# Performance work log

Hardware: AMD Instinct MI355X
Metric: run time of the kernel (lower is better)

Reference implementation:

```python
import math
import jax, jax.numpy as jnp
from jax import lax

D_MODEL = 1024
BATCH = 2
SEQ = 16384
DEPTH = 1
DEC_BATCH = 16
DEC_SEQ = 16

CHUNK = 64
D_SSM = D_MODEL // 2
SSM_GROUP = 16
N_SSM_GROUPS = D_SSM // SSM_GROUP
SSM_STATE = 64
D_CONV = D_MODEL - D_SSM
CONV_WIDTH = 31
N_MEM = 256
MEM_HEADS = 4
MEM_HEAD_DIM = D_MODEL // MEM_HEADS
D_FF = 4 * D_MODEL
D_IN = D_SSM + 2 * D_CONV
DT_MIN = 1e-3
DT_MAX = 1e-1
LN_EPS = 1e-5
ALPHA = (2.0 * DEPTH) ** 0.25
BETA = (8.0 * DEPTH) ** -0.25


def layer_norm(x, g, b):
    xf = x.astype(jnp.float32)
    mu = jnp.mean(xf, axis=-1, keepdims=True)
    var = jnp.mean(jnp.square(xf - mu), axis=-1, keepdims=True)
    y = (xf - mu) * lax.rsqrt(var + LN_EPS) * g.astype(jnp.float32) + b.astype(jnp.float32)
    return y.astype(x.dtype)


def s5_discretize(a_re, a_im, log_dt, b_re, b_im):
    f32 = jnp.float32
    a_re = a_re.astype(f32)
    a_im = a_im.astype(f32)
    b_re = b_re.astype(f32)
    b_im = b_im.astype(f32)
    dt = jnp.exp(log_dt.astype(f32))[:, None]
    mag = jnp.exp(a_re * dt)
    ang = a_im * dt
    ab_re = mag * jnp.cos(ang)
    ab_im = mag * jnp.sin(ang)
    den = a_re * a_re + a_im * a_im
    p = ab_re - 1.0
    q = ab_im
    c_re = ((p * a_re + q * a_im) / den)[..., None]
    c_im = ((q * a_re - p * a_im) / den)[..., None]
    bb_re = c_re * b_re - c_im * b_im
    bb_im = c_re * b_im + c_im * b_re
    return ab_re, ab_im, bb_re, bb_im


def s5_block(h0_re, h0_im, u, ab_re, ab_im, bb_re, bb_im, c_re, c_im):
    bu_re = jnp.einsum("gnp,btgp->btgn", bb_re, u)
    bu_im = jnp.einsum("gnp,btgp->btgn", bb_im, u)
    a_re = jnp.broadcast_to(ab_re, bu_re.shape)
    a_im = jnp.broadcast_to(ab_im, bu_im.shape)

    def combine(e1, e2):
        a1r, a1i, b1r, b1i = e1
        a2r, a2i, b2r, b2i = e2
        return (a2r * a1r - a2i * a1i,
                a2r * a1i + a2i * a1r,
                a2r * b1r - a2i * b1i + b2r,
                a2r * b1i + a2i * b1r + b2i)

    pw_re, pw_im, hz_re, hz_im = lax.associative_scan(combine, (a_re, a_im, bu_re, bu_im), axis=1)
    h_re = hz_re + pw_re * h0_re[:, None] - pw_im * h0_im[:, None]
    h_im = hz_im + pw_re * h0_im[:, None] + pw_im * h0_re[:, None]
    y = (jnp.einsum("gpn,btgn->btgp", c_re, h_re)
         - jnp.einsum("gpn,btgn->btgp", c_im, h_im))
    return h_re[:, -1], h_im[:, -1], y


def s5_mixer(u, h0_re, h0_im, lw):
    f32 = jnp.float32
    bsz, t_len, _ = u.shape
    uf = u.astype(f32).reshape(bsz, t_len, N_SSM_GROUPS, SSM_GROUP)
    ab_re, ab_im, bb_re, bb_im = s5_discretize(lw["ssm_a_re"], lw["ssm_a_im"], lw["ssm_log_dt"],
                                               lw["ssm_b_re"], lw["ssm_b_im"])
    c_re = lw["ssm_c_re"].astype(f32)
    c_im = lw["ssm_c_im"].astype(f32)
    h0_re = h0_re.astype(f32)
    h0_im = h0_im.astype(f32)
    if t_len > CHUNK:
        n_blk = t_len // CHUNK
        ub = uf.reshape(bsz, n_blk, CHUNK, N_SSM_GROUPS, SSM_GROUP).transpose(1, 0, 2, 3, 4)

        def step(carry, u_blk):
            hr, hi = carry
            hr, hi, y_blk = s5_block(hr, hi, u_blk, ab_re, ab_im, bb_re, bb_im, c_re, c_im)
            return (hr, hi), y_blk

        (h_re, h_im), ys = lax.scan(step, (h0_re, h0_im), ub)
        y = ys.transpose(1, 0, 2, 3, 4).reshape(bsz, t_len, D_SSM)
    else:
        h_re, h_im, y = s5_block(h0_re, h0_im, uf, ab_re, ab_im, bb_re, bb_im, c_re, c_im)
        y = y.reshape(bsz, t_len, D_SSM)
    z = jax.nn.gelu(y + lw["ssm_d"].astype(f32) * u.astype(f32))
    out = z * jax.nn.sigmoid(z @ lw["glu_w"].astype(f32) + lw["glu_b"].astype(f32))
    return out.astype(u.dtype), h_re, h_im


def conv_mixer(pa, pg, conv_buf, lw):
    v = pa * jax.nn.sigmoid(pg)
    vp = jnp.concatenate([conv_buf.astype(v.dtype), v], axis=1)
    h = lax.conv_general_dilated(vp, lw["conv_w"][:, None, :].astype(v.dtype),
                                 window_strides=(1,), padding="VALID",
                                 dimension_numbers=("NWC", "WIO", "NWC"),
                                 feature_group_count=D_CONV)
    h = h + lw["conv_b"].astype(v.dtype)
    h = jax.nn.swish(layer_norm(h, lw["conv_ln_g"], lw["conv_ln_b"]))
    return h, vp[:, -(CONV_WIDTH - 1):]


def memory_kv(mem, w_k, w_v):
    bsz = mem.shape[0]
    k = (mem @ w_k).reshape(bsz, N_MEM, MEM_HEADS, MEM_HEAD_DIM)
    v = (mem @ w_v).reshape(bsz, N_MEM, MEM_HEADS, MEM_HEAD_DIM)
    return k, v


def memory_attend(x, mem_k, mem_v, w_q, w_o):
    bsz, t_len, _ = x.shape
    q = (x @ w_q).reshape(bsz, t_len, MEM_HEADS, MEM_HEAD_DIM)
    s = jnp.einsum("bthd,bmhd->bhtm", q, mem_k.astype(q.dtype),
                   preferred_element_type=jnp.float32) * (MEM_HEAD_DIM ** -0.5)
    p = jax.nn.softmax(s, axis=-1).astype(x.dtype)
    o = jnp.einsum("bhtm,bmhd->bthd", p, mem_v.astype(x.dtype)).reshape(bsz, t_len, D_MODEL)
    return o @ w_o


def encoder_layer(x, h0_re, h0_im, conv_buf, mem_k, mem_v, lw):
    proj = x @ lw["w_in"]
    u = proj[..., :D_SSM]
    pa = proj[..., D_SSM:D_SSM + D_CONV]
    pg = proj[..., D_SSM + D_CONV:]
    ya, h_re, h_im = s5_mixer(u, h0_re, h0_im, lw)
    yb, new_conv = conv_mixer(pa, pg, conv_buf, lw)
    mix = jnp.concatenate([ya, yb.astype(ya.dtype)], axis=-1) @ lw["w_out"]
    x = layer_norm(ALPHA * x + mix, lw["ln1_g"], lw["ln1_b"])
    att = memory_attend(x, mem_k, mem_v, lw["mem_w_q"], lw["mem_w_o"])
    x = layer_norm(ALPHA * x + att, lw["ln2_g"], lw["ln2_b"])
    hid = jnp.square(jax.nn.relu(x @ lw["mlp_w1"] + lw["mlp_b1"]))
    x = layer_norm(ALPHA * x + hid @ lw["mlp_w2"] + lw["mlp_b2"], lw["ln3_g"], lw["ln3_b"])
    return x, h_re, h_im, new_conv


def setup_inputs(seed: int = 0) -> dict:
    key = jax.random.key(seed)
    ks = jax.random.split(key, 40)
    f32 = jnp.float32
    nrm = lambda k, shape, s: (jax.random.normal(k, shape, f32) * s)
    L = DEPTH
    n_idx = jnp.arange(SSM_STATE, dtype=f32)
    inp = {}
    inp["x_prompt"] = nrm(ks[0], (BATCH, SEQ, D_MODEL), 1.0)
    inp["x_sample"] = nrm(ks[1], (DEC_BATCH, DEC_SEQ, D_MODEL), 1.0)
    inp["state_ssm_re"] = nrm(ks[2], (L, DEC_BATCH, N_SSM_GROUPS, SSM_STATE), 0.5)
    inp["state_ssm_im"] = nrm(ks[3], (L, DEC_BATCH, N_SSM_GROUPS, SSM_STATE), 0.5)
    inp["cache_conv"] = nrm(ks[4], (L, DEC_BATCH, CONV_WIDTH - 1, D_CONV), 1.0)
    inp["cache_mem_k"] = nrm(ks[5], (L, DEC_BATCH, N_MEM, MEM_HEADS, MEM_HEAD_DIM), 1.0)
    inp["cache_mem_v"] = nrm(ks[6], (L, DEC_BATCH, N_MEM, MEM_HEADS, MEM_HEAD_DIM), BETA)
    inp["mem_prompt"] = nrm(ks[7], (BATCH, N_MEM, D_MODEL), 1.0)
    inp["w_in"] = nrm(ks[8], (L, D_MODEL, D_IN), D_MODEL ** -0.5)
    inp["ssm_a_re"] = -0.5 + nrm(ks[9], (L, N_SSM_GROUPS, SSM_STATE), 0.01)
    inp["ssm_a_im"] = math.pi * n_idx + nrm(ks[10], (L, N_SSM_GROUPS, SSM_STATE), 0.01)
    inp["ssm_log_dt"] = jax.random.uniform(ks[11], (L, N_SSM_GROUPS), f32,
                                           minval=math.log(DT_MIN), maxval=math.log(DT_MAX))
    inp["ssm_b_re"] = nrm(ks[12], (L, N_SSM_GROUPS, SSM_STATE, SSM_GROUP), (2 * SSM_GROUP) ** -0.5)
    inp["ssm_b_im"] = nrm(ks[13], (L, N_SSM_GROUPS, SSM_STATE, SSM_GROUP), (2 * SSM_GROUP) ** -0.5)
    inp["ssm_c_re"] = nrm(ks[14], (L, N_SSM_GROUPS, SSM_GROUP, SSM_STATE), SSM_STATE ** -0.5)
    inp["ssm_c_im"] = nrm(ks[15], (L, N_SSM_GROUPS, SSM_GROUP, SSM_STATE), SSM_STATE ** -0.5)
    inp["ssm_d"] = nrm(ks[16], (L, D_SSM), 1.0)
    inp["glu_w"] = nrm(ks[17], (L, D_SSM, D_SSM), D_SSM ** -0.5)
    inp["glu_b"] = nrm(ks[18], (L, D_SSM), 0.01)
    inp["conv_w"] = nrm(ks[19], (L, CONV_WIDTH, D_CONV), CONV_WIDTH ** -0.5)
    inp["conv_b"] = nrm(ks[20], (L, D_CONV), 0.01)
    inp["conv_ln_g"] = 1.0 + nrm(ks[21], (L, D_CONV), 0.02)
    inp["conv_ln_b"] = nrm(ks[22], (L, D_CONV), 0.02)
    inp["w_out"] = nrm(ks[23], (L, D_MODEL, D_MODEL), BETA * D_MODEL ** -0.5)
    inp["ln1_g"] = 1.0 + nrm(ks[24], (L, D_MODEL), 0.02)
    inp["ln1_b"] = nrm(ks[25], (L, D_MODEL), 0.02)
    inp["mem_w_q"] = nrm(ks[26], (L, D_MODEL, D_MODEL), D_MODEL ** -0.5)
    inp["mem_w_k"] = nrm(ks[27], (L, D_MODEL, D_MODEL), D_MODEL ** -0.5)
    inp["mem_w_v"] = nrm(ks[28], (L, D_MODEL, D_MODEL), BETA * D_MODEL ** -0.5)
    inp["mem_w_o"] = nrm(ks[29], (L, D_MODEL, D_MODEL), BETA * D_MODEL ** -0.5)
    inp["ln2_g"] = 1.0 + nrm(ks[30], (L, D_MODEL), 0.02)
    inp["ln2_b"] = nrm(ks[31], (L, D_MODEL), 0.02)
    inp["mlp_w1"] = nrm(ks[32], (L, D_MODEL, D_FF), BETA * D_MODEL ** -0.5)
    inp["mlp_b1"] = nrm(ks[33], (L, D_FF), 0.01)
    inp["mlp_w2"] = nrm(ks[34], (L, D_FF, D_MODEL), BETA * D_FF ** -0.5)
    inp["mlp_b2"] = nrm(ks[35], (L, D_MODEL), 0.01)
    inp["ln3_g"] = 1.0 + nrm(ks[36], (L, D_MODEL), 0.02)
    inp["ln3_b"] = nrm(ks[37], (L, D_MODEL), 0.02)
# ... rest of the reference not shown
```

## Files before the change

### kernel.hip

```cpp
#include <hip/hip_runtime.h>
#include <hip/hip_cooperative_groups.h>
#include <cstdio>
#include <cstdint>
namespace cg = cooperative_groups;

#define LAS __attribute__((address_space(3)))
typedef unsigned short bf16_t;
typedef short bf16x8 __attribute__((ext_vector_type(8)));
typedef float f32x4 __attribute__((ext_vector_type(4)));
typedef float f32x2 __attribute__((ext_vector_type(2)));
typedef unsigned u32x4 __attribute__((ext_vector_type(4)));
typedef unsigned u32x2 __attribute__((ext_vector_type(2)));
typedef __bf16 bf16v2 __attribute__((ext_vector_type(2)));

constexpr int DM = 1024, SEQ = 16384, NB = 2, NP = NB * SEQ, NSB = 16, NST = 16, NS = NSB * NST, R = NP + NS, RPAD = R + 256;
constexpr int DSSM = 512, DCONV = 512, DIN = 1536, DFF = 4096, NMEM = 256, NH = 4, HD = 256, NG = 32, NSTATE = 64, CW = 31;
constexpr float ALPHA = 1.189207115002721f;
constexpr float LN_EPS = 1e-5f;
constexpr size_t O_Y = 0, O_SRP = (size_t)R * DM, O_SIP = O_SRP + 4096, O_CVP = O_SIP + 4096, O_MKP = O_CVP + 30720, O_MVP = O_MKP + 524288,
                 O_SRS = O_MVP + 524288, O_SIS = O_SRS + 32768, O_CVS = O_SIS + 32768;
constexpr size_t MiB = 1u << 20;
constexpr size_t WS_WIN = 1 * MiB, WS_GLU = 4 * MiB, WS_WOUT = 5 * MiB, WS_WQ = 7 * MiB, WS_WKV = 9 * MiB, WS_WO = 13 * MiB, WS_W1 = 15 * MiB, WS_W2 = 23 * MiB,
                 WS_SSMW = 460 * MiB  , WS_M1 = 33 * MiB  , WS_WST = 34 * MiB  , WS_MEMB = 35 * MiB  ,
                 WS_KB = 36 * MiB  , WS_VT = 45 * MiB  ;
// ... 486 lines not shown
        const float abr = mag * cs, abi = mag * sn, den = are * are + aim * aim, pp = abr - 1.f, q = abi;
        cfr[tid] = (pp * are + q * aim) / den; cfi[tid] = (q * are - pp * aim) / den;
        float xr = 1.f, xi = 0.f;
#pragma unroll
        for (int k = 0; k < 9; ++k) { pwr[k * 64 + tid] = xr; pwi[k * 64 + tid] = xi; const float nr = xr * abr - xi * abi, ni = xr * abi + xi * abr; xr = nr; xi = ni; }
        if (part == 0) ((f32x2*)(p.ws + WS_M1))[g * 64 + tid] = (f32x2){pwr[8 * 64 + tid], pwi[8 * 64 + tid]};
    }
    for (int e = tid; e < 1024; e += 512) { cre[e] = c_re[e]; cim[e] = c_im[e]; }
    __syncthreads();
    for (int e = tid; e < 1024; e += 512) { const int n = e >> 4; const float br = b_re[e], bi = b_im[e]; bbr[e] = cfr[n] * br - cfi[n] * bi; bbi[e] = cfr[n] * bi + cfi[n] * br; }
    __syncthreads();
    if (fa < 64 && fb > 32) {
        for (int e = tid; e < 2048; e += 512) { const int l = e >> 8, pch = (e >> 4) & 15, q = e & 15; float s = 0.f;
            for (int n = 0; n < 64; ++n) { const float cr = cre[pch * 64 + n], ci = cim[pch * 64 + n], ar = pwr[l * 64 + n], ai = pwi[l * 64 + n];
                const float zr = cr * ar - ci * ai, zi = cr * ai + ci * ar; s += zr * bbr[n * 16 + q] - zi * bbi[n * 16 + q]; }
            kc[e] = s; }
    }
    __syncthreads();
    bf16_t* dst = (bf16_t*)(p.ws + WS_SSMW) + (size_t)g * SSM_FRAG_ELEMS;
    for (int e = fa * 512 + tid; e < fb * 512; e += 512) {
        const int f = e >> 9, l = (e >> 3) & 63, ee = e & 7, lo = l & 15, gq = l >> 4; float v;
        if (f < 32) { const int i = f >> 2, ks = f & 3, np = 16 * i + lo, k = 32 * ks + 8 * gq + ee, sI = k >> 4, q = k & 15, n = np & 63;
            const float ar = pwr[(7 - sI) * 64 + n], ai = pwi[(7 - sI) * 64 + n], br = bbr[n * 16 + q], bi = bbi[n * 16 + q];
            v = (np < 64) ? (ar * br - ai * bi) : (ar * bi + ai * br); }
        else if (f < 64) { const int t = (f - 32) >> 2, ks = (f - 32) & 3, k = 32 * ks + 8 * gq + ee, sI = k >> 4, q = k & 15;
            v = (sI <= t) ? kc[(t - sI) * 256 + lo * 16 + q] : 0.f; }
        else { const int t = (f - 64) >> 2, kap = (f - 64) & 3, tile = (ee < 4) ? 2 * kap : 2 * kap + 1, np = 16 * tile + 4 * gq + (ee & 3), n = np & 63;
            const float cr = cre[lo * 64 + n], ci = cim[lo * 64 + n], ar = pwr[(t + 1) * 64 + n], ai = pwi[(t + 1) * 64 + n];
            v = (np < 64) ? (cr * ar - ci * ai) : -(cr * ai + ci * ar); }
        dst[e] = f2bf(v);
    }
}

__device__ __forceinline__ void p0_prologue(const Params& p, const Frame& F0) {
    const Frame F = fresh(F0);
    LAS float* scr = (LAS float*)(F.lds + F.wave * 16384);
    const int gw = F.vcu * 8 + F.wave, NGW = F.G * 8;
    bf16_t* Win_t = (bf16_t*)(p.ws + WS_WIN); bf16_t* Glu_t = (bf16_t*)(p.ws + WS_GLU); bf16_t* Wout_t = (bf16_t*)(p.ws + WS_WOUT); bf16_t* Wq_t = (bf16_t*)(p.ws + WS_WQ);
    bf16_t* Wkv_t = (bf16_t*)(p.ws + WS_WKV); bf16_t* Wo_t = (bf16_t*)(p.ws + WS_WO); bf16_t* W1_t = (bf16_t*)(p.ws + WS_W1); bf16_t* W2_t = (bf16_t*)(p.ws + WS_W2);
    bf16_t* Vt = (bf16_t*)(p.ws + WS_VT);
    constexpr int I_IN = 16 * 48, I_GLU = 8 * 16, I_SQ = 16 * 32, I_1 = 16 * 128, I_2 = 64 * 32, I_VT = 16 * 4 * 32;
    constexpr int NITEMS = I_IN + I_GLU + 5 * I_SQ + I_1 + I_2 + I_VT;
    for (int it = gw; it < NITEMS; it += NGW) {
        int r = it;
        if (r < I_IN) { const int kb = r / 48, nb = r % 48; transpose_item(p.in[8], DM, DIN, Win_t, DM, 64 * kb, 32 * nb, win_dest_row(32 * nb), scr, F.lane); continue; } r -= I_IN;
        if (r < I_GLU) { const int kb = r / 16, nb = r % 16; transpose_item(p.in[17], DSSM, DSSM, Glu_t, DSSM, 64 * kb, 32 * nb, 32 * nb, scr, F.lane); continue; } r -= I_GLU;
        if (r < 5 * I_SQ) { const int w = r / I_SQ, q = r % I_SQ, kb = q / 32, nb = q % 32;
            const float* src = w == 0 ? p.in[23] : w == 1 ? p.in[26] : w == 2 ? p.in[27] : w == 3 ? p.in[28] : p.in[29];
            bf16_t* dst = w == 0 ? Wout_t : w == 1 ? Wq_t : w == 2 ? Wkv_t : w == 3 ? Wkv_t + (size_t)DM * DM : Wo_t;
            float* csp = (float*)(p.ws + WS_CSP);
            if (w == 1) transpose_item(src, DM, DM, dst, DM, 64 * kb, 32 * nb, 32 * nb, scr, F.lane, p.in[24], p.in[25], csp, csp + 16 * DM);
            else transpose_item(src, DM, DM, dst, DM, 64 * kb, 32 * nb, 32 * nb, scr, F.lane);
            continue; } r -= 5 * I_SQ;
        if (r < I_1) { const int kb = r / 128, nb = r % 128; float* csp = (float*)(p.ws + WS_CSP) + 32 * DM; transpose_item(p.in[32], DM, DFF, W1_t, DM, 64 * kb, 32 * nb, 32 * nb, scr, F.lane, p.in[30], p.in[31], csp, csp + 16 * DFF); continue; } r -= I_1;
        if (r < I_2) { const int kb = r / 32, nb = r % 32; transpose_item(p.in[34], DFF, DM, W2_t, DFF, 64 * kb, 32 * nb, 32 * nb, scr, F.lane); continue; } r -= I_2;
        { const int js = r / 128, q = r % 128, kb = q / 32, nb = q % 32;
          transpose_item(p.in[6] + (size_t)js * NMEM * DM, NMEM, DM, Vt + (size_t)(2 + js) * DM * NMEM, NMEM, 64 * kb, 32 * nb, 32 * nb, scr, F.lane); }
    }
    {
        const size_t gt = (size_t)F.vcu * 512 + F.tid, NT = (size_t)F.G * 512;
        bf16_t* Xb = (bf16_t*)(p.ws + WS_XB); bf16_t* Kb = (bf16_t*)(p.ws + WS_KB); bf16_t* Mb = (bf16_t*)(p.ws + WS_MEMB);
        constexpr size_t C_X = (size_t)R * DM / 8, C_XP = (size_t)NP * DM / 8, C_K = (size_t)NSB * NMEM * DM / 8, C_M = (size_t)NB * NMEM * DM / 8;
        constexpr size_t C_ALL = C_X + C_K + C_M;
        for (size_t i0 = gt; i0 < C_ALL; i0 += 4 * NT) {
            f32x4 a[4], b[4]; bf16_t* dst[4]; bool ok[4];
#pragma unroll
            for (int q = 0; q < 4; ++q) {
                const size_t i = i0 + q * NT; ok[q] = i < C_ALL; const size_t ic = ok[q] ? i : gt; const float* src;
                if (ic < C_X) { src = (ic < C_XP) ? p.in[0] + ic * 8 : p.in[1] + (ic - C_XP) * 8; dst[q] = Xb + ic * 8; }
                else if (ic < C_X + C_K) { const size_t k = ic - C_X; src = p.in[5] + k * 8; dst[q] = Kb + (size_t)NB * NMEM * DM + k * 8; }
                else { const size_t k = ic - C_X - C_K; src = p.in[7] + k * 8; dst[q] = Mb + k * 8; }
                a[q] = __builtin_nontemporal_load((const f32x4*)src); b[q] = __builtin_nontemporal_load((const f32x4*)(src + 4));
            }
#pragma unroll
            for (int q = 0; q < 4; ++q) if (ok[q]) *(u32x4*)dst[q] = pg8::pack8(a[q], b[q]);
        }
        for (size_t i = gt; i < (size_t)NSB * 14 * DCONV / 4; i += NT) { const size_t e = i * 4, js = e / (14 * DCONV), rem = e % (14 * DCONV);
            *(f32x4*)(p.out + O_CVS + js * 30 * DCONV + rem) = *(const f32x4*)(p.in[4] + js * 30 * DCONV + 16 * DCONV + rem); }
    }
    for (int w = blockIdx.x; w < NG * 8; w += F.G) ssm_tables(p, w & (NG - 1), w >> 5, (LAS float*)F.lds, F.tid);
    __syncthreads();
}

template <bool PASS2>
__device__ __forceinline__ void ssm_phase(const Params& p, const Frame& F0) {
    const Frame F = fresh(F0);
    const bf16_t* Ub = (const bf16_t*)(p.ws + WS_UB); bf16_t* Zb = (bf16_t*)(p.ws + WS_ZB);
    float* Wst = (float*)(p.ws + WS_WST);
    const int lane = F.lane, j = lane & 15, gq = lane >> 4;
    for (int pr = blockIdx.x; pr < 256; pr += F.G) {
        const int g = 4 * (pr & 7) + ((pr >> 3) & 3), subset = pr >> 5;
        __syncthreads();
        { const u32x4* src = (const u32x4*)((const bf16_t*)(p.ws + WS_SSMW) + (size_t)g * SSM_FRAG_ELEMS);
          for (int e = F.tid; e < SSM_FRAG_ELEMS / 8; e += 512) ((LAS u32x4*)F.lds)[e] = src[e];
          if (F.tid < 64) ((LAS f32x2*)(F.lds + SSM_M1_OFF))[F.tid] = ((const f32x2*)(p.ws + WS_M1))[g * 64 + F.tid]; }
        __syncthreads();
        const LAS bf16x8* frag = (const LAS bf16x8*)F.lds + lane;
        const LAS f32x4* m1t = (const LAS f32x4*)(F.lds + SSM_M1_OFF) + 2 * gq;
        const int b = subset >> 2, wch = (subset & 3) * 8 + F.wave;
        f32x4 xs[8];
#pragma unroll
        for (int i = 0; i < 8; ++i) xs[i] = (f32x4){0.f, 0.f, 0.f, 0.f};
        if (PASS2 && wch > 0) {
            const float* wb = Wst + (size_t)((g * 2 + b) * 32) * 128;
#pragma unroll
            for (int i = 0; i < 4; ++i) {
                __builtin_amdgcn_sched_barrier(0);
                const f32x4 ma = m1t[8 * i], mb = m1t[8 * i + 1];
                float pr_[4] = {ma[0], ma[2], mb[0], mb[2]}, pi_[4] = {ma[1], ma[3], mb[1], mb[3]};
#pragma unroll
                for (int r = 0; r < 4; ++r) {
#pragma unroll
                    for (int s2 = 0; s2 < 6; ++s2) { const float nr = pr_[r] * pr_[r] - pi_[r] * pi_[r], ni = 2.f * pr_[r] * pi_[r]; pr_[r] = nr; pi_[r] = ni; } }
                f32x4 wre[2], wim[2]; int ex[2];
#pragma unroll
                for (int e = 0; e < 2; ++e) { const int w = j + 16 * e; const bool ok = w < wch; ex[e] = ok ? (wch - 1 - w) : 0; const int wc_ = ok ? w : 0;
                    const f32x4 lr = *(const f32x4*)(wb + wc_ * 128 + 16 * i + 4 * gq), li = *(const f32x4*)(wb + wc_ * 128 + 64 + 16 * i + 4 * gq);
                    wre[e] = ok ? lr : (f32x4){0.f, 0.f, 0.f, 0.f}; wim[e] = ok ? li : (f32x4){0.f, 0.f, 0.f, 0.f}; }
                float fr_[2][4], fi_[2][4];
#pragma unroll
                for (int e = 0; e < 2; ++e)
#pragma unroll
                    for (int r = 0; r < 4; ++r) { fr_[e][r] = 1.f; fi_[e][r] = 0.f; }
#pragma unroll
                for (int bit = 0; bit < 5; ++bit) {
#pragma unroll
                    for (int e = 0; e < 2; ++e) { const bool on = (ex[e] >> bit) & 1;
#pragma unroll
                        for (int r = 0; r < 4; ++r) { const float qr = on ? pr_[r] : 1.f, qi = on ? pi_[r] : 0.f;
                            const float nr = fr_[e][r] * qr - fi_[e][r] * qi, ni = fr_[e][r] * qi + fi_[e][r] * qr; fr_[e][r] = nr; fi_[e][r] = ni; } }
                    if (bit < 4) {
#pragma unroll
                        for (int r = 0; r < 4; ++r) { const float nr = pr_[r] * pr_[r] - pi_[r] * pi_[r], ni = 2.f * pr_[r] * pi_[r]; pr_[r] = nr; pi_[r] = ni; } }
                }
                f32x4 hr, hi;
#pragma unroll
                for (int r = 0; r < 4; ++r) { hr[r] = fr_[0][r] * wre[0][r] - fi_[0][r] * wim[0][r] + fr_[1][r] * wre[1][r] - fi_[1][r] * wim[1][r];
                                              hi[r] = fr_[0][r] * wim[0][r] + fi_[0][r] * wre[0][r] + fr_[1][r] * wim[1][r] + fi_[1][r] * wre[1][r]; }
#pragma unroll
                for (int r = 0; r < 4; ++r) { hr[r] += dppf<DPP_SHR(1)>(hr[r]); hi[r] += dppf<DPP_SHR(1)>(hi[r]); hr[r] += dppf<DPP_SHR(2)>(hr[r]); hi[r] += dppf<DPP_SHR(2)>(hi[r]);
                                              hr[r] += dppf<DPP_SHR(4)>(hr[r]); hi[r] += dppf<DPP_SHR(4)>(hi[r]); hr[r] += dppf<DPP_SHR(8)>(hr[r]); hi[r] += dppf<DPP_SHR(8)>(hi[r]); }
                xs[i] = hr; xs[i + 4] = hi;
            }
        }
        const int nch = 4 + ((PASS2 && F.wave < 2) ? 1 : 0);
        const int jsamp = subset * 2 + F.wave;
#define SSM_ROW0(cc_) (((cc_) == 4) ? (NP + jsamp * NST) : (b * SEQ + (wch * 4 + (cc_)) * 128))
#define SSM_NSUB(cc_) (((cc_) == 4) ? 2 : 16)
#define SSM_LOAD_U(dst, dstu, cc_) { const int r0_ = SSM_ROW0(cc_), ns_ = SSM_NSUB(cc_); const bool ok_ = j < ns_; const int jj_ = ok_ ? j : 0; \
            _Pragma("unroll") for (int ks = 0; ks < 4; ++ks) { const int s_ = 2 * ks + (gq >> 1); \
                const bf16x8 v_ = *(const bf16x8*)(Ub + (size_t)(r0_ + 8 * jj_ + s_) * DSSM + g * 16 + 8 * (gq & 1)); dst[ks] = ok_ ? v_ : (bf16x8){0, 0, 0, 0, 0, 0, 0, 0}; } \
            if (PASS2) { _Pragma("unroll") for (int t = 0; t < 8; ++t) dstu[t] = *(const u32x2*)(Ub + (size_t)(r0_ + 8 * jj_ + t) * DSSM + g * 16 + 4 * gq); } }
        bf16x8 uf[4], ufn[4]; u32x2 uw[8], uwn[8];
        SSM_LOAD_U(uf, uw, 0)
        for (int cc = 0; cc < nch; ++cc) {
            asm volatile("" ::: "memory");
            const bool samp = (cc == 4);
            const int row0 = SSM_ROW0(cc), nsub = SSM_NSUB(cc), js = jsamp;
            if (samp) {
#pragma unroll
                for (int i = 0; i < 4; ++i) { xs[i] = *(const f32x4*)(p.in[2] + (size_t)(js * NG + g) * 64 + 16 * i + 4 * gq); xs[i + 4] = *(const f32x4*)(p.in[3] + (size_t)(js * NG + g) * 64 + 16 * i + 4 * gq); } }
            if (cc + 1 < nch) SSM_LOAD_U(ufn, uwn, cc + 1)
            unsigned hw[4][4];
#pragma unroll
            for (int i = 0; i < 4; ++i) {
                __builtin_amdgcn_sched_barrier(0);
                f32x4 Er = (f32x4){0.f, 0.f, 0.f, 0.f}, Ei = Er;
#pragma unroll
                for (int ks = 0; ks < 4; ++ks) { Er = __builtin_amdgcn_mfma_f32_16x16x32_bf16(frag[(i * 4 + ks) * 64], uf[ks], Er, 0, 0, 0);
                                                 Ei = __builtin_amdgcn_mfma_f32_16x16x32_bf16(frag[((i + 4) * 4 + ks) * 64], uf[ks], Ei, 0, 0, 0); }
                const f32x4 ma = m1t[8 * i], mb = m1t[8 * i + 1];
                float mr[4] = {ma[0], ma[2], mb[0], mb[2]}, mi[4] = {ma[1], ma[3], mb[1], mb[3]};
                float hr[4], hi[4];
#pragma unroll
                for (int r = 0; r < 4; ++r) { hr[r] = dppf<DPP_ROR(1)>(xs[i][r]); hi[r] = dppf<DPP_ROR(1)>(xs[i + 4][r]);
                    if (j == 0) { Er[r] += mr[r] * hr[r] - mi[r] * hi[r]; Ei[r] += mr[r] * hi[r] + mi[r] * hr[r]; } }
#define SSM_SCAN_STEP(D, SQ) { _Pragma("unroll") for (int r = 0; r < 4; ++r) { \
                    const float sr = dppf<DPP_SHR(D)>(Er[r]), si = dppf<DPP_SHR(D)>(Ei[r]); \
                    Er[r] += mr[r] * sr - mi[r] * si; Ei[r] += mr[r] * si + mi[r] * sr; \
                    if (SQ) { const float nr = mr[r] * mr[r] - mi[r] * mi[r], ni = 2.f * mr[r] * mi[r]; mr[r] = nr; mi[r] = ni; } } }
                SSM_SCAN_STEP(1, 1) SSM_SCAN_STEP(2, 1) SSM_SCAN_STEP(4, 1) SSM_SCAN_STEP(8, 0)
#undef SSM_SCAN_STEP
                if constexpr (PASS2) {
                    float vr[4], vi[4];
#pragma unroll
                    for (int r = 0; r < 4; ++r) { const float pr_ = dppf<DPP_ROR(1)>(Er[r]), pi_ = dppf<DPP_ROR(1)>(Ei[r]); vr[r] = (j == 0) ? hr[r] : pr_; vi[r] = (j == 0) ? hi[r] : pi_; }
                    hw[i >> 1][2 * (i & 1)] = cvt_pk_bf16(vr[0], vr[1]); hw[i >> 1][2 * (i & 1) + 1] = cvt_pk_bf16(vr[2], vr[3]);
                    hw[2 + (i >> 1)][2 * (i & 1)] = cvt_pk_bf16(vi[0], vi[1]); hw[2 + (i >> 1)][2 * (i & 1) + 1] = cvt_pk_bf16(vi[2], vi[3]);
                }
                xs[i] = Er; xs[i + 4] = Ei;
            }
            __builtin_amdgcn_sched_barrier(0);
            asm volatile("" ::: "memory");
            if constexpr (PASS2) {
                bf16x8 hf[4];
#pragma unroll
                for (int kap = 0; kap < 4; ++kap) hf[kap] = __builtin_bit_cast(bf16x8, (u32x4){hw[kap][0], hw[kap][1], hw[kap][2], hw[kap][3]});
                const f32x4 dv = *(const f32x4*)(p.in[16] + g * 16 + 4 * gq);
#pragma unroll
                for (int t = 0; t < 8; ++t) {
                    asm volatile("" ::: "memory");
                    f32x4 y = (f32x4){0.f, 0.f, 0.f, 0.f};
#pragma unroll
                    for (int ks = 0; ks < 4; ++ks) y = __builtin_amdgcn_mfma_f32_16x16x32_bf16(frag[(32 + t * 4 + ks) * 64], uf[ks], y, 0, 0, 0);
#pragma unroll
                    for (int kap = 0; kap < 4; ++kap) y = __builtin_amdgcn_mfma_f32_16x16x32_bf16(frag[(64 + t * 4 + kap) * 64], hf[kap], y, 0, 0, 0);
                    if (j < nsub) {
                        const size_t off = (size_t)(row0 + 8 * j + t) * DSSM + g * 16 + 4 * gq;
                        const u32x2 uu = uw[t];
                        const float z0 = gelu_tanh(y[0] + dv[0] * bf_lo(uu.x)), z1 = gelu_tanh(y[1] + dv[1] * bf_hi(uu.x)), z2 = gelu_tanh(y[2] + dv[2] * bf_lo(uu.y)), z3 = gelu_tanh(y[3] + dv[3] * bf_hi(uu.y));
                        *(u32x2*)(Zb + off) = (u32x2){cvt_pk_bf16(z0, z1), cvt_pk_bf16(z2, z3)};
                    }
                }
                if (samp) { if (j == 1) {
#pragma unroll
                        for (int i = 0; i < 4; ++i) { *(f32x4*)(p.out + O_SRS + (size_t)(js * NG + g) * 64 + 16 * i + 4 * gq) = xs[i]; *(f32x4*)(p.out + O_SIS + (size_t)(js * NG + g) * 64 + 16 * i + 4 * gq) = xs[i + 4]; } } }
                else if (cc == 3 && wch == 31 && j == 15) {
#pragma unroll
                    for (int i = 0; i < 4; ++i) { *(f32x4*)(p.out + O_SRP + (size_t)(b * NG + g) * 64 + 16 * i + 4 * gq) = xs[i]; *(f32x4*)(p.out + O_SIP + (size_t)(b * NG + g) * 64 + 16 * i + 4 * gq) = xs[i + 4]; }
                }
            }
#pragma unroll
            for (int ks = 0; ks < 4; ++ks) uf[ks] = ufn[ks];
            if (PASS2) {
#pragma unroll
                for (int t = 0; t < 8; ++t) uw[t] = uwn[t]; }
        }
#undef SSM_ROW0
#undef SSM_NSUB
#undef SSM_LOAD_U
        if constexpr (!PASS2) { if (j == 15) { float* wb = Wst + (size_t)((g * 2 + b) * 32 + wch) * 128;
#pragma unroll
                for (int i = 0; i < 4; ++i) { *(f32x4*)(wb + 16 * i + 4 * gq) = xs[i]; *(f32x4*)(wb + 64 + 16 * i + 4 * gq) = xs[i + 4]; } } }
    }
    __syncthreads();
}

template <int PMODE>
// ... 26 lines not shown
        for (int i = 0; i < 45; ++i) { P0[i] = __builtin_amdgcn_perm(wv[i + 1], wv[i], 0x05040100u); P1[i] = __builtin_amdgcn_perm(wv[i + 1], wv[i], 0x07060302u); }
        P0[45] = wv[45] & 0xffffu; P1[45] = wv[45] >> 16;
        f32x2 acc[16];
#pragma unroll
        for (int k = 0; k < 16; ++k) {
            float a0 = cb.x, a1 = cb.y;
#pragma unroll
            for (int m = 0; m < 16; ++m) {
                a0 = __builtin_amdgcn_fdot2_f32_bf16(__builtin_bit_cast(bf16v2, P0[k + 2 * m]), __builtin_bit_cast(bf16v2, wp0[m]), a0, false);
                a1 = __builtin_amdgcn_fdot2_f32_bf16(__builtin_bit_cast(bf16v2, P1[k + 2 * m]), __builtin_bit_cast(bf16v2, wp1[m]), a1, false);
            }
            acc[k] = (f32x2){a0, a1};
        }
        if (unit + F.G < R / 32) CONV_LOAD(unit + F.G)
        if constexpr (PMODE != 0) { float sk = 0.f;
#pragma unroll
            for (int k = 0; k < 16; ++k) sk += acc[k].x + acc[k].y;
            if (sk == 12345.678f) Cat[0] = 0; continue; }
        LDS_BARRIER();
#pragma unroll
        for (int k = 0; k < 16; ++k) { red[((hb * 32 + k) * 8 + (tt >> 5)) * 33 + (tt & 31)] = acc[k].x + acc[k].y; red[((hb * 32 + 16 + k) * 8 + (tt >> 5)) * 33 + (tt & 31)] = acc[k].x * acc[k].x + acc[k].y * acc[k].y; }
        LDS_BARRIER();
        { const int pair = F.tid >> 3, oct = F.tid & 7; float s = 0.f;
#pragma unroll
          for (int k = 0; k < 32; ++k) s += red[(pair * 8 + oct) * 33 + k];
          s += __shfl_xor(s, 1); s += __shfl_xor(s, 2); s += __shfl_xor(s, 4);
          LDS_BARRIER();
          if (oct == 0) red[pair] = s; }
        LDS_BARRIER();
        if (F.tid < 32) { const int h2 = F.tid >> 4, k = F.tid & 15; const float mean = red[h2 * 32 + k] * (1.f / DCONV), ex2 = red[h2 * 32 + 16 + k] * (1.f / DCONV);
            stat[F.tid] = (f32x2){mean, __builtin_amdgcn_rsqf(fmaxf(ex2 - mean * mean, 0.f) + LN_EPS)}; }
        LDS_BARRIER();
#pragma unroll
        for (int k = 0; k < 16; ++k) { const f32x2 st = stat[hb * 16 + k];
            const float a = (acc[k].x - st.x) * st.y * lg.x + lb.x, b = (acc[k].y - st.x) * st.y * lg.y + lb.y;
            *(unsigned*)(Cat + (size_t)(row0 + k) * DM + DSSM + c0) = cvt_pk_bf16(a * sigmoidf_(a), b * sigmoidf_(b)); }
    }
#undef CONV_LOAD
    __syncthreads();
}


__device__ __forceinline__ void colsum_finalize(const Params& p, const Frame& F0) {
    const Frame F = fresh(F0);
    const float* csp = (const float*)(p.ws + WS_CSP); float* csf = (float*)(p.ws + WS_CSF);
    for (int i = F.vcu * 512 + F.tid; i < 2 * DM + 2 * DFF; i += F.G * 512) {
        const float* src; int N, n; float add = 0.f;
        if (i < DM) { src = csp; N = DM; n = i; } else if (i < 2 * DM) { src = csp + 16 * DM; N = DM; n = i - DM; }
        else if (i < 2 * DM + DFF) { src = csp + 32 * DM; N = DFF; n = i - 2 * DM; } else { src = csp + 32 * DM + 16 * DFF; N = DFF; n = i - 2 * DM - DFF; add = p.in[33][n]; }
        float s = 0.f;
#pragma unroll
        for (int kb = 0; kb < 16; ++kb) s += src[(size_t)kb * N + n];
        csf[i] = s + add;
    }
}

__device__ __forceinline__ void ln_bf16_phase(const Frame& F0, const bf16_t* T, bf16_t* X, const float* gam, const float* bet) {
    const Frame F = fresh(F0);
    const int gw = F.vcu * 8 + F.wave, NGW = F.G * 8;
    f32x4 g4[4], b4[4];
#pragma unroll
    for (int h = 0; h < 2; ++h) { g4[2 * h] = *(const f32x4*)(gam + h * 512 + F.lane * 8); g4[2 * h + 1] = *(const f32x4*)(gam + h * 512 + F.lane * 8 + 4);
        b4[2 * h] = *(const f32x4*)(bet + h * 512 + F.lane * 8); b4[2 * h + 1] = *(const f32x4*)(bet + h * 512 + F.lane * 8 + 4); }
    for (int m = gw; m < R; m += NGW) {
        f32x4 v[4]; float s = 0.f;
#pragma unroll
        for (int h = 0; h < 2; ++h) { pg8::unpack8(*(const u32x4*)(T + (size_t)m * DM + h * 512 + F.lane * 8), v[2 * h], v[2 * h + 1]); }
#pragma unroll
        for (int q = 0; q < 4; ++q) s += (v[q][0] + v[q][1]) + (v[q][2] + v[q][3]);
        const float mean = wave_sum(s) * (1.f / DM); float s2 = 0.f;
#pragma unroll
        for (int q = 0; q < 4; ++q) { v[q] = v[q] - mean; s2 += (v[q][0] * v[q][0] + v[q][1] * v[q][1]) + (v[q][2] * v[q][2] + v[q][3] * v[q][3]); }
        const float rstd = __builtin_amdgcn_rsqf(wave_sum(s2) * (1.f / DM) + LN_EPS);
#pragma unroll
        for (int h = 0; h < 2; ++h) *(u32x4*)(X + (size_t)m * DM + h * 512 + F.lane * 8) = pg8::pack8(v[2 * h] * rstd * g4[2 * h] + b4[2 * h], v[2 * h + 1] * rstd * g4[2 * h + 1] + b4[2 * h + 1]);
    }
}
__device__ __forceinline__ void ln_f32_inplace_phase(const Frame& F0, float* Y, const float* gam, const float* bet) {
    const Frame F = fresh(F0);
    const int gw = F.vcu * 8 + F.wave, NGW = F.G * 8;
    f32x4 g4[4], b4[4];
#pragma unroll
    for (int q = 0; q < 4; ++q) { g4[q] = *(const f32x4*)(gam + q * 256 + F.lane * 4); b4[q] = *(const f32x4*)(bet + q * 256 + F.lane * 4); }
    const bool xl = (F.G == 256);
    const int xx = gw >> 8, wv = gw & 255, nit = xl ? 9 : (R + 2 * NGW - 1) / (2 * NGW);
    for (int it = 0; it < nit; ++it) {
        int m0, m1; bool ok0, ok1;
        if (xl) { const int k0 = 2 * it, k1 = k0 + 1;
            m0 = (k0 < 16) ? 256 * (16 * xx + (k0 < 8 ? 8 + k0 : k0 - 8)) + wv : NP + 32 * xx + wv; ok0 = (k0 < 16) || (wv < 32);
            m1 = 256 * (16 * xx + (k1 < 8 ? 8 + k1 : k1 - 8)) + wv; ok1 = k1 < 16; }
        else { m0 = gw + it * 2 * NGW; m1 = m0 + NGW; ok0 = m0 < R; ok1 = m1 < R; }
        const int mm0 = ok0 ? m0 : 0, mm1 = ok1 ? m1 : mm0;
        f32x4 v[2][4];
#pragma unroll
        for (int q = 0; q < 4; ++q) { v[0][q] = *(const f32x4*)(Y + (size_t)mm0 * DM + q * 256 + F.lane * 4); v[1][q] = *(const f32x4*)(Y + (size_t)mm1 * DM + q * 256 + F.lane * 4); }
#pragma unroll
        for (int h = 0; h < 2; ++h) {
            float s = 0.f;
#pragma unroll
            for (int q = 0; q < 4; ++q) s += (v[h][q][0] + v[h][q][1]) + (v[h][q][2] + v[h][q][3]);
            const float mean = wave_sum(s) * (1.f / DM); float s2 = 0.f;
#pragma unroll
            for (int q = 0; q < 4; ++q) { v[h][q] = v[h][q] - mean; s2 += (v[h][q][0] * v[h][q][0] + v[h][q][1] * v[h][q][1]) + (v[h][q][2] * v[h][q][2] + v[h][q][3] * v[h][q][3]); }
            const float rstd = __builtin_amdgcn_rsqf(wave_sum(s2) * (1.f / DM) + LN_EPS);
            if (h == 0 ? ok0 : ok1) {
                float* yo = Y + (size_t)(h == 0 ? m0 : m1) * DM;
#pragma unroll
                for (int q = 0; q < 4; ++q) __builtin_nontemporal_store(v[h][q] * rstd * g4[q] + b4[q], (f32x4*)(yo + q * 256 + F.lane * 4));
            }
        }
    }
}

#define XB_TMO      128
#define XB_XCNT(j)  (256  + 64 * (j))
#define XB_XSUB(j)  (1280 + 64 * (j))
#define XB_XGEN(j)  (2304 + 64 * (j))
#define XB_TOP      3328
#define XB_TOPGEN   3392
#define XCD_BAR_WORDS 3456
#define XB_SPIN_CAP (1u << 18)
__device__ __forceinline__ unsigned xb_ld(unsigned* p)              { return __hip_atomic_load(p, __ATOMIC_RELAXED, __HIP_MEMORY_SCOPE_AGENT); }
__device__ __forceinline__ unsigned xb_add(unsigned* p, unsigned v) { return __hip_atomic_fetch_add(p, v, __ATOMIC_RELAXED, __HIP_MEMORY_SCOPE_AGENT); }
__device__ __forceinline__ unsigned xb_xcc_id() { return (unsigned)__builtin_amdgcn_s_getreg((3 << 11) | 20) & 0xFu; }
#define XB_SPIN(cond, bar) do { unsigned _sp = 0; while (cond) { __builtin_amdgcn_s_sleep(1); \
    if ((++_sp & 255u) == 0u) { if (xb_ld(&(bar)[XB_TMO])) break; if (_sp > XB_SPIN_CAP) { atomicAdd(&(bar)[XB_TMO], 1u); break; } } } } while (0)
struct XcdBarrier { unsigned* bar; unsigned x; volatile LAS unsigned* st; };
__device__ __forceinline__ XcdBarrier xcd_barrier_post(unsigned* bar, volatile LAS unsigned* st) {
    XcdBarrier b; b.bar = bar; b.x = xb_xcc_id(); b.st = st;
    if (threadIdx.x == 0) (void)xb_add(&bar[XB_XCNT(b.x)], 1u);
    return b;
}
__device__ __forceinline__ void xcd_barrier_complete(unsigned* bar, unsigned x, unsigned& nloc, unsigned& nx) {
    const unsigned G = gridDim.x * gridDim.y * gridDim.z;
    unsigned sum, cnt, mine, sp = 0u;
    for (;;) {
        sum = 0u; cnt = 0u; mine = 0u;
#pragma unroll
        for (unsigned j = 0; j < 16; ++j) { const unsigned c = xb_ld(&bar[XB_XCNT(j)]); sum += c; cnt += (c > 0u) ? 1u : 0u; mine = (j == x) ? c : mine; }
        if (sum == G) break;
        __builtin_amdgcn_s_sleep(1);
        if ((++sp & 255u) == 0u) { if (xb_ld(&bar[XB_TMO])) break; if (sp > XB_SPIN_CAP) { atomicAdd(&bar[XB_TMO], 1u); break; } }
    }
    nloc = mine > 0u ? mine : 1u; nx = cnt > 0u ? cnt : 1u;
}
__device__ __forceinline__ void xcd_barrier(const XcdBarrier& b) {
    asm volatile("s_waitcnt vmcnt(0)" ::: "memory");
    __syncthreads();
    if (threadIdx.x == 0) {
        unsigned* bar = b.bar;
        __builtin_amdgcn_s_waitcnt(0);
        unsigned nloc = b.st[0], nx = b.st[1];
        if (nloc == 0u) { xcd_barrier_complete(bar, b.x, nloc, nx); b.st[0] = nloc; b.st[1] = nx; }
        const unsigned old = xb_add(&bar[XB_XSUB(b.x)], 1u);
        const unsigned gen = old / nloc;
        if (old + 1u == (gen + 1u) * nloc) {
            __builtin_amdgcn_fence(__ATOMIC_RELEASE, "agent");
            asm volatile("s_waitcnt vmcnt(0)" ::: "memory");
            const unsigned og = xb_add(&bar[XB_TOP], 1u);
            const unsigned tg = og / nx;
            if (og + 1u == (tg + 1u) * nx) xb_add(&bar[XB_TOPGEN], 1u);
            else XB_SPIN(xb_ld(&bar[XB_TOPGEN]) == tg, bar);
            __builtin_amdgcn_fence(__ATOMIC_ACQUIRE, "agent");
            xb_add(&bar[XB_XGEN(b.x)], 1u);
            asm volatile("s_waitcnt vmcnt(0)" ::: "memory");
        } else {
            XB_SPIN(xb_ld(&bar[XB_XGEN(b.x)]) == gen, bar);
            __builtin_amdgcn_fence(__ATOMIC_ACQUIRE, "agent");
            asm volatile("s_waitcnt vmcnt(0)" ::: "memory");
        }
    }
    __syncthreads();
}

__global__ void __launch_bounds__(512, 2) fwd_megakernel(Params p) {
    extern __shared__ __attribute__((aligned(16))) unsigned char lds_raw[];
    cg::grid_group grid = cg::this_grid();
    Frame F; F.lds = (LAS unsigned char*)lds_raw; F.tid = threadIdx.x; F.lane = F.tid & 63; F.wave = __builtin_amdgcn_readfirstlane(F.tid >> 6);
    F.G = gridDim.x; { const int bx = blockIdx.x; F.vcu = (F.G % 8 == 0) ? (bx % 8) * (F.G / 8) + bx / 8 : bx; }
    const int c = blockIdx.x, G = F.G;
    unsigned char* ws = p.ws;
    bf16_t* Xb = (bf16_t*)(ws + WS_XB); bf16_t* Ub = (bf16_t*)(ws + WS_UB); bf16_t* Vb = (bf16_t*)(ws + WS_VB); bf16_t* Zb = (bf16_t*)(ws + WS_ZB); bf16_t* Cat = (bf16_t*)(ws + WS_CAT);
    bf16_t* T1 = (bf16_t*)(ws + WS_T1); f32x2* ST1 = (f32x2*)(ws + WS_ST1); f32x2* ST2 = (f32x2*)(ws + WS_ST2); const float* CSF = (const float*)(ws + WS_CSF); bf16_t* Qb = (bf16_t*)(ws + WS_QB); bf16_t* Pb = (bf16_t*)(ws + WS_PB); bf16_t* Ob = (bf16_t*)(ws + WS_OB);
    bf16_t* T2 = (bf16_t*)(ws + WS_T2); bf16_t* Hb = (bf16_t*)(ws + WS_HB);
    bf16_t* Kb = (bf16_t*)(ws + WS_KB); bf16_t* Vt = (bf16_t*)(ws + WS_VT); bf16_t* Mb = (bf16_t*)(ws + WS_MEMB);
    using namespace pg8;
    { volatile LAS unsigned* st0 = (volatile LAS unsigned*)(F.lds + RING_BYTES + 12288); if (F.tid < 4) st0[F.tid] = 0u; }
    __syncthreads();
    const XcdBarrier xbar = xcd_barrier_post((unsigned*)ws, (volatile LAS unsigned*)(F.lds + RING_BYTES + 12288));
#define GRID_BAR() xcd_barrier(xbar)

    if constexpr (PHASE_MASK & 1) p0_prologue(p, F);
    if constexpr (PROBE_DUP & 1) p0_prologue(p, F);
    if (p.ws == nullptr) grid.sync();
    GRID_BAR();
    for (int rep = 0; rep < ((PROBE_DUP & 2048) ? 2 : 1); ++rep)
    if constexpr (PHASE_MASK & 2) { const bf16_t* Win_t = (const bf16_t*)(ws + WS_WIN); const bf16_t* Wkv_t = (const bf16_t*)(ws + WS_WKV);
      RegSched S; S.init(Xb, DM, Win_t, DM, NP, DIN, G, c); EpiWin E{Ub, Vb, p.out};
      gemm_phase<EpiWin, RegSched, true>(F.lds, GemmDesc{DM, DM, DM}, S, E);
      small_gemm<EpiWin, false>(F.lds, Xb + (size_t)NP * DM, DM, Win_t, DM, DM, 4, 8, NP, 0, E, G, c);
      small_gemm<EpiWin, true>(F.lds, Xb + (size_t)NP * DM, DM, Win_t, DM, DM, 4, 16, NP, 0, E, G, (c + G - 32) % G);
      { EpiKv E2{Kb, Vt, p.out, 0, nullptr}; small_gemm<EpiKv, false>(F.lds, Mb, DM, Wkv_t, DM, DM, 8, 16, 0, 0, E2, G, (c + G - 96) % G); }
      { EpiKv E2{Kb, Vt, p.out, 1, (bf16_t*)(ws + WS_V16)}; small_gemm<EpiKv, false>(F.lds, Mb, DM, Wkv_t + (size_t)DM * DM, DM, DM, 8, 16, 0, 0, E2, G, (c + G - 224) % G); }
        }
    GRID_BAR();
    colsum_finalize(p, F);
    if constexpr (PHASE_MASK & 4) ssm_phase<false>(p, F);
    if constexpr (PHASE_MASK & 8) conv_phase<0>(p, F);
    {
        const bf16_t* Wo_t = (const bf16_t*)(ws + WS_WO); const bf16_t* V16 = (const bf16_t*)(ws + WS_V16); bf16_t* NT = (bf16_t*)(ws + WS_NT);
#pragma unroll 1
        for (int q = 0; q < 8; ++q) { const int b = q >> 2, h = q & 3;
            EpiGen<0> E{NT + (size_t)b * DM * DM, DM, nullptr, 0, nullptr, 1.f};
            small_gemm<EpiGen<0>, false>(F.lds, Wo_t + h * 256, DM, V16 + (size_t)(b * NMEM) * DM + h * 256, DM, HD, 16, 4, 0, h * 256, E, G, (c + G - (64 * q) % G) % G); }
    }
    if constexpr (PROBE_DUP & 2) ssm_phase<false>(p, F);
    if constexpr (PROBE_DUP & 4) conv_phase<0>(p, F);
    if constexpr (PROBE_DUP & 32) conv_phase<1>(p, F);
    if constexpr (PROBE_DUP & 64) conv_phase<2>(p, F);
    GRID_BAR();
    if constexpr (PHASE_MASK & 16) ssm_phase<true>(p, F);
    if constexpr (PROBE_DUP & 8) ssm_phase<true>(p, F);
    GRID_BAR();
    if constexpr (PHASE_MASK & 32) { RegSched S; S.init(Zb, DSSM, (const bf16_t*)(ws + WS_GLU), DSSM, NP, DSSM, G, c); EpiGen<4> E{Cat, DM, Zb, DSSM, p.in[18], 1.f};
      gemm_phase<EpiGen<4>, RegSched, true>(F.lds, GemmDesc{DSSM, DSSM, DSSM}, S, E);
      small_gemm<EpiGen<4>, false>(F.lds, Zb + (size_t)NP * DSSM, DSSM, (const bf16_t*)(ws + WS_GLU), DSSM, DSSM, 4, 8, NP, 0, E, G, c); }
    GRID_BAR();
    if constexpr (PHASE_MASK & 64) { RegSched S; S.init(Cat, DM, (const bf16_t*)(ws + WS_WOUT), DM, NP, DM, G, c); EpiLn<1> E{T1, DM, Xb, nullptr, ST1, nullptr, nullptr, nullptr, 1.f, 0};
      gemm_phase<EpiLn<1>, RegSched, true>(F.lds, GemmDesc{DM, DM, DM}, S, E);
      small_gemm<EpiLn<1>, false>(F.lds, Cat + (size_t)NP * DM, DM, (const bf16_t*)(ws + WS_WOUT), DM, DM, 4, 16, NP, 0, E, G, c); }
    GRID_BAR();
    if constexpr (PHASE_MASK & 256) { RegSched S; S.init(T1, DM, (const bf16_t*)(ws + WS_WQ), DM, NP, DM, G, c); EpiLn<2> E{Qb, DM, nullptr, ST1, nullptr, CSF, CSF + DM, nullptr, 0.0625f, 0}; E.prep(S, F.lds + RING_BYTES);
      gemm_phase<EpiLn<2>, RegSched, true>(F.lds, GemmDesc{DM, DM, DM}, S, E);
      small_gemm<EpiLn<2>, false>(F.lds, T1 + (size_t)NP * DM, DM, (const bf16_t*)(ws + WS_WQ), DM, DM, 4, 16, NP, 0, E, G, c); }
    GRID_BAR();
    for (int rep = 0; rep < ((PROBE_DUP & 1024) ? 2 : 1); ++rep)
    if constexpr (PHASE_MASK & 512) { AttSched S{Qb, Kb, 0, G, c, 0}; EpiSoftmax E{Pb};
      gemm_phase<EpiSoftmax, AttSched, true>(F.lds, GemmDesc{HD, DM, DM}, S, E); }
    asm volatile("s_waitcnt vmcnt(0)" ::: "memory"); __syncthreads();
    if (F.tid == 0) { __builtin_amdgcn_fence(__ATOMIC_ACQUIRE, "agent"); asm volatile("s_waitcnt vmcnt(0)" ::: "memory"); }
    __syncthreads();
    if constexpr (PHASE_MASK & 1024) { AttSched S{Pb, Vt, 1, G, c, 512}; EpiGen<0> E{Ob, DM, nullptr, 0, nullptr, 1.f};
      gemm_phase<EpiGen<0>, AttSched, true>(F.lds, GemmDesc{NMEM, DM, NMEM}, S, E); }
    GRID_BAR();
    if constexpr (PHASE_MASK & 2048) { BatchSched S; S.init(Pb, DM, (const bf16_t*)(ws + WS_NT), DM, NP, DM, G, c); EpiLn<3> E{T2, DM, T1, ST1, ST2, p.in[24], p.in[25], nullptr, 1.f, 0}; E.prep(S, F.lds + RING_BYTES);
      gemm_phase<EpiLn<3>, BatchSched, true>(F.lds, GemmDesc{DM, DM, DM}, S, E);
      small_gemm<EpiLn<3>, false>(F.lds, Ob + (size_t)NP * DM, DM, (const bf16_t*)(ws + WS_WO), DM, DM, 4, 16, NP, 0, E, G, c); }
    GRID_BAR();
    if constexpr (PHASE_MASK & 4096) { RegSched S; S.init(T2, DM, (const bf16_t*)(ws + WS_W1), DM, NP, DFF, G, c); EpiLn<4> E{Hb, DFF, nullptr, ST2, nullptr, CSF + 2 * DM, CSF + 2 * DM + DFF, nullptr, 1.f, 0}; E.prep(S, F.lds + RING_BYTES);
      gemm_phase<EpiLn<4>, RegSched, true>(F.lds, GemmDesc{DM, DM, DM}, S, E);
      small_gemm<EpiLn<4>, false>(F.lds, T2 + (size_t)NP * DM, DM, (const bf16_t*)(ws + WS_W1), DM, DM, 4, 64, NP, 0, E, G, c); }
    GRID_BAR();
    if constexpr (PHASE_MASK & 8192) { RegSched S; S.init(Hb, DFF, (const bf16_t*)(ws + WS_W2), DFF, NP, DM, G, c); EpiLn<5> E{p.out, DM, T2, ST2, nullptr, p.in[30], p.in[31], p.in[35], 1.f, 0}; E.prep(S, F.lds + RING_BYTES);
      gemm_phase<EpiLn<5>, RegSched, true>(F.lds, GemmDesc{DFF, DFF, DFF}, S, E);
      small_gemm<EpiLn<5>, false>(F.lds, Hb + (size_t)NP * DFF, DFF, (const bf16_t*)(ws + WS_W2), DFF, DFF, 4, 16, NP, 0, E, G, c); }
    GRID_BAR();
    if constexpr (PROBE_DUP & 4096) { GRID_BAR(); GRID_BAR(); GRID_BAR(); GRID_BAR(); }
    if constexpr (PHASE_MASK & 16384) ln_f32_inplace_phase(F, p.out, p.in[36], p.in[37]);
}

extern "C" void kernel_launch(void* const* d_in, const int* in_sizes, int n_in, void* d_out, int out_size, void* d_ws, size_t ws_size, hipStream_t stream) {
    static int grid = 0;
    if (grid == 0) {
        if (n_in != 38 || ws_size < WS_END) { fprintf(stderr, "kernel_launch: unexpected n_in %d / ws_size %zu (need %zu)\n", n_in, ws_size, (size_t)WS_END); grid = -1; return; }
        int dev = 0, cus = 0, per_cu = 0;
        hipGetDevice(&dev); hipDeviceGetAttribute(&cus, hipDeviceAttributeMultiprocessorCount, dev);
        hipFuncSetAttribute((const void*)fwd_megakernel, hipFuncAttributeMaxDynamicSharedMemorySize, LDS_BYTES);
        hipOccupancyMaxActiveBlocksPerMultiprocessor(&per_cu, (const void*)fwd_megakernel, 512, LDS_BYTES);
        if (per_cu < 1) { fprintf(stderr, "kernel_launch: occupancy query says %d blocks per CU\n", per_cu); per_cu = 1; }
        grid = cus;
        if (grid > 256) grid = 256;
    }
    if (grid < 0) return;
    Params p{};
    for (int i = 0; i < 38; ++i) p.in[i] = (const float*)d_in[i];
    p.out = (float*)d_out; p.ws = (unsigned char*)d_ws;
    hipMemsetAsync(d_ws, 0, 16384, stream);
    void* args[] = {&p};
    hipError_t e = hipLaunchCooperativeKernel((const void*)fwd_megakernel, dim3(grid), dim3(512), args, LDS_BYTES, stream);
    if (e != hipSuccess) fprintf(stderr, "cooperative launch failed: %s (grid %d)\n", hipGetErrorString(e), grid);
}
```

Measured before the change: 1.219 ms.

## Move sample-stream SSM chunk ahead of grid barrier; simplify final LayerNorm row mapping

The sample-stream SSM chunk starts from the carried state and does not need the prompt prefix states, yet it used to run inside the second SSM pass. It now runs in its own phase before the barrier, on blocks 8..71 with all eight waves covering the 16 samples, so it overlaps with the conv and output-projection work instead of lengthening the second pass. That pass now handles only the four prompt chunks per wave. Separately, the final LayerNorm drops its XCD-aware row mapping for a plain strided loop, which removes special-case logic but may lose cache locality across chiplets.

```diff
diff --git a/kernel.hip b/kernel.hip
--- a/kernel.hip
+++ b/kernel.hip
@@ -592,14 +592,14 @@
     __syncthreads();
 }
 
-template <bool PASS2>
+template <bool PASS2, int SAMP = 0>
 __device__ __forceinline__ void ssm_phase(const Params& p, const Frame& F0) {
     const Frame F = fresh(F0);
     const bf16_t* Ub = (const bf16_t*)(p.ws + WS_UB); bf16_t* Zb = (bf16_t*)(p.ws + WS_ZB);
     float* Wst = (float*)(p.ws + WS_WST);
     const int lane = F.lane, j = lane & 15, gq = lane >> 4;
-    for (int pr = blockIdx.x; pr < 256; pr += F.G) {
-        const int g = 4 * (pr & 7) + ((pr >> 3) & 3), subset = pr >> 5;
+    for (int pr = SAMP ? (int)blockIdx.x - 8 : (int)blockIdx.x; SAMP ? (pr >= 0 && pr < 64) : (pr < 256); pr += F.G) {
+        const int g = SAMP ? (pr >> 1) : 4 * (pr & 7) + ((pr >> 3) & 3), subset = SAMP ? 0 : pr >> 5;
         __syncthreads();
         { const u32x4* src = (const u32x4*)((const bf16_t*)(p.ws + WS_SSMW) + (size_t)g * SSM_FRAG_ELEMS);
           for (int e = F.tid; e < SSM_FRAG_ELEMS / 8; e += 512) ((LAS u32x4*)F.lds)[e] = src[e];
@@ -611,7 +611,7 @@
         f32x4 xs[8];
 #pragma unroll
         for (int i = 0; i < 8; ++i) xs[i] = (f32x4){0.f, 0.f, 0.f, 0.f};
-        if (PASS2 && wch > 0) {
+        if (PASS2 && !SAMP && wch > 0) {
             const float* wb = Wst + (size_t)((g * 2 + b) * 32) * 128;
 #pragma unroll
             for (int i = 0; i < 4; ++i) {
@@ -653,8 +653,8 @@
                 xs[i] = hr; xs[i + 4] = hi;
             }
         }
-        const int nch = 4 + ((PASS2 && F.wave < 2) ? 1 : 0);
-        const int jsamp = subset * 2 + F.wave;
+        const int nch = SAMP ? 5 : 4, cc0 = SAMP ? 4 : 0;
+        const int jsamp = SAMP ? (pr & 1) * 8 + F.wave : 0;
 #define SSM_ROW0(cc_) (((cc_) == 4) ? (NP + jsamp * NST) : (b * SEQ + (wch * 4 + (cc_)) * 128))
 #define SSM_NSUB(cc_) (((cc_) == 4) ? 2 : 16)
 #define SSM_LOAD_U(dst, dstu, cc_) { const int r0_ = SSM_ROW0(cc_), ns_ = SSM_NSUB(cc_); const bool ok_ = j < ns_; const int jj_ = ok_ ? j : 0; \
@@ -662,8 +662,8 @@
                 const bf16x8 v_ = *(const bf16x8*)(Ub + (size_t)(r0_ + 8 * jj_ + s_) * DSSM + g * 16 + 8 * (gq & 1)); dst[ks] = ok_ ? v_ : (bf16x8){0, 0, 0, 0, 0, 0, 0, 0}; } \
             if (PASS2) { _Pragma("unroll") for (int t = 0; t < 8; ++t) dstu[t] = *(const u32x2*)(Ub + (size_t)(r0_ + 8 * jj_ + t) * DSSM + g * 16 + 4 * gq); } }
         bf16x8 uf[4], ufn[4]; u32x2 uw[8], uwn[8];
-        SSM_LOAD_U(uf, uw, 0)
-        for (int cc = 0; cc < nch; ++cc) {
+        SSM_LOAD_U(uf, uw, cc0)
+        for (int cc = cc0; cc < nch; ++cc) {
             asm volatile("" ::: "memory");
             const bool samp = (cc == 4);
             const int row0 = SSM_ROW0(cc), nsub = SSM_NSUB(cc), js = jsamp;
@@ -856,18 +856,11 @@
     f32x4 g4[4], b4[4];
 #pragma unroll
     for (int q = 0; q < 4; ++q) { g4[q] = *(const f32x4*)(gam + q * 256 + F.lane * 4); b4[q] = *(const f32x4*)(bet + q * 256 + F.lane * 4); }
-    const bool xl = (F.G == 256);
-    const int xx = gw >> 8, wv = gw & 255, nit = xl ? 9 : (R + 2 * NGW - 1) / (2 * NGW);
-    for (int it = 0; it < nit; ++it) {
-        int m0, m1; bool ok0, ok1;
-        if (xl) { const int k0 = 2 * it, k1 = k0 + 1;
-            m0 = (k0 < 16) ? 256 * (16 * xx + (k0 < 8 ? 8 + k0 : k0 - 8)) + wv : NP + 32 * xx + wv; ok0 = (k0 < 16) || (wv < 32);
-            m1 = 256 * (16 * xx + (k1 < 8 ? 8 + k1 : k1 - 8)) + wv; ok1 = k1 < 16; }
-        else { m0 = gw + it * 2 * NGW; m1 = m0 + NGW; ok0 = m0 < R; ok1 = m1 < R; }
-        const int mm0 = ok0 ? m0 : 0, mm1 = ok1 ? m1 : mm0;
+    for (int m0 = gw; m0 < R; m0 += 2 * NGW) {
+        const int m1 = m0 + NGW; const bool ok1 = m1 < R; const int mm1 = ok1 ? m1 : m0;
         f32x4 v[2][4];
 #pragma unroll
-        for (int q = 0; q < 4; ++q) { v[0][q] = *(const f32x4*)(Y + (size_t)mm0 * DM + q * 256 + F.lane * 4); v[1][q] = *(const f32x4*)(Y + (size_t)mm1 * DM + q * 256 + F.lane * 4); }
+        for (int q = 0; q < 4; ++q) { v[0][q] = *(const f32x4*)(Y + (size_t)m0 * DM + q * 256 + F.lane * 4); v[1][q] = *(const f32x4*)(Y + (size_t)mm1 * DM + q * 256 + F.lane * 4); }
 #pragma unroll
         for (int h = 0; h < 2; ++h) {
             float s = 0.f;
@@ -877,7 +870,7 @@
 #pragma unroll
             for (int q = 0; q < 4; ++q) { v[h][q] = v[h][q] - mean; s2 += (v[h][q][0] * v[h][q][0] + v[h][q][1] * v[h][q][1]) + (v[h][q][2] * v[h][q][2] + v[h][q][3] * v[h][q][3]); }
             const float rstd = __builtin_amdgcn_rsqf(wave_sum(s2) * (1.f / DM) + LN_EPS);
-            if (h == 0 ? ok0 : ok1) {
+            if (h == 0 || ok1) {
                 float* yo = Y + (size_t)(h == 0 ? m0 : m1) * DM;
 #pragma unroll
                 for (int q = 0; q < 4; ++q) __builtin_nontemporal_store(v[h][q] * rstd * g4[q] + b4[q], (f32x4*)(yo + q * 256 + F.lane * 4));
@@ -981,6 +974,7 @@
     colsum_finalize(p, F);
     if constexpr (PHASE_MASK & 4) ssm_phase<false>(p, F);
     if constexpr (PHASE_MASK & 8) conv_phase<0>(p, F);
+    if constexpr (PHASE_MASK & 16) ssm_phase<true, 1>(p, F);
     {
         const bf16_t* Wo_t = (const bf16_t*)(ws + WS_WO); const bf16_t* V16 = (const bf16_t*)(ws + WS_V16); bf16_t* NT = (bf16_t*)(ws + WS_NT);
 #pragma unroll 1
```

New measurement: 1.217 ms. Within noise of the previous version (-0.2%).
